# Kernel tuning notes

Measured on AMD Instinct MI355X. Metric: run time of the kernel, lower is better.

Reference implementation:

```python
import math
import jax, jax.numpy as jnp
from jax import lax

D_MODEL = 2048
BATCH = 4
SEQ = 2048
DEPTH = 4

GDN_HEADS = 8
GDN_HEAD_DIM = 128
GDN_WIDTH = GDN_HEADS * GDN_HEAD_DIM
GDN_CONV = 4
GDN_CHUNK = 64
RWKV_HEAD_DIM = 64
RWKV_HEADS = 16
RWKV_WIDTH = RWKV_HEADS * RWKV_HEAD_DIM
RWKV_DECAY_LORA = 96
RWKV_ICLR_LORA = 96
RWKV_SHIFT_COLS = 3 * RWKV_WIDTH + RWKV_DECAY_LORA + RWKV_ICLR_LORA
RWKV_LN_EPS = 64e-5
S5_GROUP = 16
S5_WIDTH = 1024
S5_GROUPS = S5_WIDTH // S5_GROUP
S5_STATE = 64
N_BRANCH = 3
BRANCH_WIDTH = 1024
NORM_EPS = 1e-6

SPLIT_SIZES = (3 * GDN_WIDTH, GDN_WIDTH, GDN_HEADS, GDN_HEADS,
               RWKV_SHIFT_COLS, RWKV_WIDTH,
               S5_WIDTH, S5_WIDTH,
               N_BRANCH * D_MODEL)
IN_COLS = sum(SPLIT_SIZES)


def _split_cols(t, sizes):
    out, start = [], 0
    for s in sizes:
        out.append(t[..., start:start + s])
        start += s
    return out


def rms_norm(x, w, eps=NORM_EPS):
    xf = x.astype(jnp.float32)
    y = xf * lax.rsqrt(jnp.mean(xf * xf, axis=-1, keepdims=True) + eps)
    return (y * w.astype(jnp.float32)).astype(x.dtype)


def l2_normalize(x, eps=1e-6):
    return x * lax.rsqrt(jnp.sum(x * x, axis=-1, keepdims=True) + eps)


def causal_depthwise_conv(x, w):
    k_width, ch = w.shape
    return lax.conv_general_dilated(x, w[:, None, :].astype(x.dtype), window_strides=(1,),
                                    padding=[(k_width - 1, 0)],
                                    dimension_numbers=('NWC', 'WIO', 'NWC'),
                                    feature_group_count=ch)


def _to_chunks(t, n):
    bsz, _, h = t.shape[:3]
    t = t.reshape((bsz, n, GDN_CHUNK, h) + t.shape[3:])
    return t.transpose((1, 0, 3, 2) + tuple(range(4, t.ndim)))


def gated_delta_rule_chunked(q, k, v, beta, g):
    bsz, seq, h, dk = q.shape
    dv = v.shape[-1]
    n = seq // GDN_CHUNK
    q, k, v, beta, g = (_to_chunks(t, n) for t in (q, k, v, beta, g))
    g_cum = jnp.cumsum(g, axis=-1)
    idx = jnp.arange(GDN_CHUNK)
    strict = idx[:, None] > idx[None, :]
    incl = idx[:, None] >= idx[None, :]
    diff = g_cum[..., :, None] - g_cum[..., None, :]
    decay_strict = jnp.exp(jnp.where(strict, diff, -jnp.inf))
    decay_incl = jnp.exp(jnp.where(incl, diff, -jnp.inf))
    k_beta = k * beta[..., None]
    lower = jnp.einsum('nbhcd,nbhsd->nbhcs', k_beta, k) * decay_strict
    eye = jnp.eye(GDN_CHUNK, dtype=q.dtype)
    t_mat = lax.linalg.triangular_solve(eye + lower, jnp.broadcast_to(eye, lower.shape),
                                        left_side=True, lower=True)
    u = jnp.einsum('nbhcs,nbhse->nbhce', t_mat, v * beta[..., None])
    w = jnp.einsum('nbhcs,nbhsd->nbhcd', t_mat, k_beta * jnp.exp(g_cum)[..., None])
    attn = jnp.einsum('nbhcd,nbhsd->nbhcs', q, k) * decay_incl
    q_dec = q * jnp.exp(g_cum)[..., None]
    g_last = g_cum[..., -1]
    k_dec = k * jnp.exp(g_last[..., None] - g_cum)[..., None]

    def step(state, xs):
        q_i, k_i, u_i, w_i, a_i, gl_i = xs
        v_new = u_i - jnp.einsum('bhcd,bhde->bhce', w_i, state)
        o_i = (jnp.einsum('bhcd,bhde->bhce', q_i, state)
               + jnp.einsum('bhcs,bhse->bhce', a_i, v_new))
        state = state * jnp.exp(gl_i)[..., None, None] + jnp.einsum('bhcd,bhce->bhde', k_i, v_new)
        return state, o_i

    s0 = jnp.zeros((bsz, h, dk, dv), jnp.float32)
    _, o = lax.scan(step, s0, (q_dec, k_dec, u, w, attn, g_last))
    return o.transpose(1, 0, 3, 2, 4).reshape(bsz, seq, h, dv)


def gdn_branch(qkv, z, b_logit, a_logit, conv_w, a_log, dt_bias, norm_w):
    bsz, seq, _ = qkv.shape
    qkv = jax.nn.silu(causal_depthwise_conv(qkv, conv_w)).astype(jnp.float32)
    q, k, v = jnp.split(qkv, 3, axis=-1)
    hs = (bsz, seq, GDN_HEADS, GDN_HEAD_DIM)
    q = l2_normalize(q.reshape(hs)) * (GDN_HEAD_DIM ** -0.5)
    k = l2_normalize(k.reshape(hs))
    v = v.reshape(hs)
    beta = jax.nn.sigmoid(b_logit.astype(jnp.float32))
    g = -jnp.exp(a_log.astype(jnp.float32)) * jax.nn.softplus(
        a_logit.astype(jnp.float32) + dt_bias.astype(jnp.float32))
    o = gated_delta_rule_chunked(q, k, v, beta, g)
    o = rms_norm(o, norm_w) * jax.nn.silu(z.astype(jnp.float32).reshape(hs))
    return o.reshape(bsz, seq, GDN_WIDTH)


def rwkv7_scan(r, w, k, v, kk, a):
    bsz, seq, h, n = r.shape

    def step(state, xs):
        r_t, w_t, k_t, v_t, kk_t, a_t = xs
        sa = jnp.einsum('bhvk,bhk->bhv', state, -kk_t)
        state = (state * w_t[:, :, None, :] + sa[..., None] * (kk_t * a_t)[:, :, None, :]
                 + v_t[..., None] * k_t[:, :, None, :])
        return state, jnp.einsum('bhvk,bhk->bhv', state, r_t)

    xs = tuple(t.transpose(1, 0, 2, 3) for t in (r, w, k, v, kk, a))
    s0 = jnp.zeros((bsz, h, n, n), jnp.float32)
    _, y = lax.scan(step, s0, xs)
    return y.transpose(1, 0, 2, 3)


def rwkv7_branch(feat, z, mu, w0, w_up, a0, a_up, k_k, k_a, r_k, lnx_w, lnx_b):
    bsz, seq, _ = feat.shape
    f32 = jnp.float32
    feat = feat.astype(f32)
    prev = jnp.pad(feat[:, :-1], ((0, 0), (1, 0), (0, 0)))
    feat = feat + (prev - feat) * mu.astype(f32)
    r, k, v, wl, al = _split_cols(feat, (RWKV_WIDTH,) * 3 + (RWKV_DECAY_LORA, RWKV_ICLR_LORA))
    w_pre = w0.astype(f32) + jnp.tanh(wl) @ w_up.astype(f32)
    decay = jnp.exp(-jnp.exp(-jax.nn.softplus(-w_pre) - 0.5))
    a = jax.nn.sigmoid(a0.astype(f32) + al @ a_up.astype(f32))
    hs = (bsz, seq, RWKV_HEADS, RWKV_HEAD_DIM)
    kk = l2_normalize((k * k_k.astype(f32)).reshape(hs))
    k = k * (1.0 + (a - 1.0) * k_a.astype(f32))
    r, k, v, a, decay = (t.reshape(hs) for t in (r, k, v, a, decay))
    y = rwkv7_scan(r, decay, k, v, kk, a)
    mean = jnp.mean(y, axis=-1, keepdims=True)
    var = jnp.mean(jnp.square(y - mean), axis=-1, keepdims=True)
    y = ((y - mean) * lax.rsqrt(var + RWKV_LN_EPS) * lnx_w.astype(f32).reshape(RWKV_HEADS, RWKV_HEAD_DIM)
         + lnx_b.astype(f32).reshape(RWKV_HEADS, RWKV_HEAD_DIM))
    y = y + jnp.sum(r * k * r_k.astype(f32), axis=-1, keepdims=True) * v
    y = y * jax.nn.silu(z.astype(f32).reshape(hs))
    return y.reshape(bsz, seq, RWKV_WIDTH)


def s5_branch(u, z, a_re, a_im, log_dt, b_re, b_im, c_re, c_im, d_skip, glu_w, glu_b):
    bsz, seq, _ = u.shape
    f32 = jnp.float32
    u = u.astype(f32)
    ug = u.reshape(bsz, seq, S5_GROUPS, S5_GROUP)
    a_re, a_im, b_re, b_im, c_re, c_im = (t.astype(f32) for t in (a_re, a_im, b_re, b_im, c_re, c_im))
    dt = jnp.exp(log_dt.astype(f32))[:, None]
    mag = jnp.exp(a_re * dt)
    ab_re, ab_im = mag * jnp.cos(a_im * dt), mag * jnp.sin(a_im * dt)
    den = a_re * a_re + a_im * a_im
    coef_re = ((ab_re - 1.0) * a_re + ab_im * a_im) / den
    coef_im = (ab_im * a_re - (ab_re - 1.0) * a_im) / den
    bb_re = coef_re[..., None] * b_re - coef_im[..., None] * b_im
    bb_im = coef_re[..., None] * b_im + coef_im[..., None] * b_re
    bu_re = jnp.einsum('gpc,blgc->blgp', bb_re, ug)
    bu_im = jnp.einsum('gpc,blgc->blgp', bb_im, ug)
    shp = (1, seq, S5_GROUPS, S5_STATE)
    a_re_t = jnp.broadcast_to(ab_re, shp)
    a_im_t = jnp.broadcast_to(ab_im, shp)

    def combine(e1, e2):
        a1r, a1i, b1r, b1i = e1
        a2r, a2i, b2r, b2i = e2
        return (a1r * a2r - a1i * a2i, a1r * a2i + a1i * a2r,
                a2r * b1r - a2i * b1i + b2r, a2r * b1i + a2i * b1r + b2i)

    _, _, s_re, s_im = lax.associative_scan(combine, (a_re_t, a_im_t, bu_re, bu_im), axis=1)
    y = jnp.einsum('gcp,blgp->blgc', c_re, s_re) - jnp.einsum('gcp,blgp->blgc', c_im, s_im)
    y = y.reshape(bsz, seq, S5_WIDTH) + d_skip.astype(f32) * u
    y = jax.nn.gelu(y)
    y = y * jax.nn.sigmoid(y @ glu_w.astype(f32) + glu_b.astype(f32))
    return y * jax.nn.silu(z.astype(f32))


def setup_inputs(seed: int = 0) -> dict:
    key = jax.random.key(seed)
    ks = iter(jax.random.split(key, 40))
    f32 = jnp.float32

    def nrm(shape, s):
        return s * jax.random.normal(next(ks), shape, f32)

    def unif(shape, lo, hi):
        return jax.random.uniform(next(ks), shape, f32, lo, hi)

    gdn_dt = jnp.exp(unif((DEPTH, GDN_HEADS), math.log(1e-3), math.log(1e-1)))
    return {
        "x": nrm((BATCH, SEQ, D_MODEL), 1.0),
        "norm_w": 1.0 + nrm((DEPTH, D_MODEL), 0.02),
        "w_in": nrm((DEPTH, D_MODEL, IN_COLS), D_MODEL ** -0.5),
        "gdn_conv_w": nrm((DEPTH, GDN_CONV, 3 * GDN_WIDTH), GDN_CONV ** -0.5),
        "gdn_a_log": jnp.log(unif((DEPTH, GDN_HEADS), 1.0, 16.0)),
        "gdn_dt_bias": jnp.log(jnp.expm1(gdn_dt)),
        "gdn_norm_w": 1.0 + nrm((DEPTH, GDN_HEAD_DIM), 0.02),
        "rwkv_mu": unif((DEPTH, RWKV_SHIFT_COLS), 0.0, 1.0),
        "rwkv_w0": unif((DEPTH, RWKV_WIDTH), -6.5, -1.5),
        "rwkv_w_up": nrm((DEPTH, RWKV_DECAY_LORA, RWKV_WIDTH), 0.5 * RWKV_DECAY_LORA ** -0.5),
        "rwkv_a0": nrm((DEPTH, RWKV_WIDTH), 0.1),
        "rwkv_a_up": nrm((DEPTH, RWKV_ICLR_LORA, RWKV_WIDTH), 0.5 * RWKV_ICLR_LORA ** -0.5),
        "rwkv_k_k": 0.85 + nrm((DEPTH, RWKV_WIDTH), 0.05),
        "rwkv_k_a": 1.0 + nrm((DEPTH, RWKV_WIDTH), 0.05),
        "rwkv_r_k": nrm((DEPTH, RWKV_HEADS, RWKV_HEAD_DIM), 0.1),
        "rwkv_lnx_w": 1.0 + nrm((DEPTH, RWKV_WIDTH), 0.02),
        "rwkv_lnx_b": nrm((DEPTH, RWKV_WIDTH), 0.02),
        "s5_a_re": -0.5 + nrm((DEPTH, S5_GROUPS, S5_STATE), 0.01),
        "s5_a_im": jnp.pi * jnp.arange(S5_STATE, dtype=f32)[None, None, :] + nrm((DEPTH, S5_GROUPS, S5_STATE), 0.01),
        "s5_log_dt": unif((DEPTH, S5_GROUPS), math.log(1e-3), math.log(1e-1)),
        "s5_b_re": nrm((DEPTH, S5_GROUPS, S5_STATE, S5_GROUP), (2 * S5_GROUP) ** -0.5),
        "s5_b_im": nrm((DEPTH, S5_GROUPS, S5_STATE, S5_GROUP), (2 * S5_GROUP) ** -0.5),
        "s5_c_re": nrm((DEPTH, S5_GROUPS, S5_GROUP, S5_STATE), (2 * S5_STATE) ** -0.5),
        "s5_c_im": nrm((DEPTH, S5_GROUPS, S5_GROUP, S5_STATE), (2 * S5_STATE) ** -0.5),
        "s5_d": nrm((DEPTH, S5_WIDTH), 1.0),
        "s5_glu_w": nrm((DEPTH, S5_WIDTH, S5_WIDTH), S5_WIDTH ** -0.5),
        "s5_glu_b": nrm((DEPTH, S5_WIDTH), 0.02),
# ... rest of the reference not shown
```

## Files before the change

kernel.hip:

```cpp
#include <hip/hip_runtime.h>
#include <hip/hip_cooperative_groups.h>
#include <cstdio>
#include <cstdint>
namespace cg = cooperative_groups;
namespace pg8 {
#define PG8_LAS __attribute__((address_space(3)))
typedef unsigned short bf16_t;
typedef short bf16x8 __attribute__((ext_vector_type(8)));
typedef float f32x4 __attribute__((ext_vector_type(4)));
typedef unsigned u32x4 __attribute__((ext_vector_type(4)));
constexpr int BM = 256, BK = 64, HALF = 128, HTB = HALF * BK * 2  , STAGE_BYTES = 8 * HTB, NXCD = 8, WGM = 8;

__host__ __device__ __forceinline__ int lds_byte(int r, int c) { const int st = (r >> 4) * 2 + (c >> 5), rr = r & 15, cc = c & 31, ob = rr * 64 + cc * 2; return st * 1024 + (ob ^ (((ob >> 9) & 1) << 5)); }
__host__ __device__ __forceinline__ void stage_rc(int b, int& R, int& C) { const int st = b / 1024, sb = b % 1024, swz = sb ^ (((sb >> 9) & 1) << 5); R = (st >> 1) * 16 + swz / 64; C = (st & 1) * 32 + (swz % 64) / 2; }
__host__ __device__ __forceinline__ int perm32(int rho) { const int n = rho >> 4, i = rho & 15; return 8 * (i >> 2) + 4 * n + (i & 3); }

struct Unit { int pm, pn; };
struct Gemm { const bf16_t* A; const bf16_t* Bt; int M, N, K, ld; };

struct StaticOrder {
    int nM, nN, nwg, G, c;
    __host__ __device__ void init(int M, int N, int G_, int c_) { nM = M / BM; nN = N / BM; nwg = nM * nN; G = G_; c = c_; }
    __host__ __device__ bool next(int i, Unit& u) const {
        const long L = (long)i * G + c; if (L >= nwg) return false;
// ... 169 lines not shown
typedef unsigned u32x4 __attribute__((ext_vector_type(4)));
typedef unsigned u32x2 __attribute__((ext_vector_type(2)));
typedef float f32x4 __attribute__((ext_vector_type(4)));
typedef float f32x2 __attribute__((ext_vector_type(2)));
typedef short bf16x8_t __attribute__((ext_vector_type(8)));

constexpr int NBATCH = 4, SEQ = 2048, TOK = NBATCH * SEQ, DM = 2048, DEPTH = 4;
constexpr int NIN = 16592, NINP = 16640;
constexpr int C_GQKV = 0, C_GZ = 3072, C_GB = 4096, C_GA = 4104, C_RF = 4112, C_RZ = 7376, C_SU = 8400, C_SZ = 9424, C_GATE = 10448;
constexpr int NWAVES = 8, NTHREADS = 512;
constexpr int LDS_BYTES = 147456;
constexpr int PH_PER_LAYER = 6, NPHASES = 2 + DEPTH * PH_PER_LAYER;

constexpr size_t MiB = 1u << 20;
constexpr size_t WS_WIN = 0, WS_WGLU = 260 * MiB, WS_WBR = 268 * MiB, WS_WOUT = 316 * MiB, WS_XN = 348 * MiB, WS_PROJ = 380 * MiB;
constexpr size_t WS_GQ = 640 * MiB, WS_GK = 672 * MiB, WS_GV = 704 * MiB, WS_GEG = 736 * MiB, WS_GBE = 737 * MiB, WS_GO = 738 * MiB;
constexpr size_t WS_RR = 770 * MiB, WS_RW = 802 * MiB, WS_RK = 834 * MiB, WS_RV = 866 * MiB, WS_RKK = 898 * MiB, WS_RKA = 930 * MiB, WS_RBON = 962 * MiB, WS_RY = 963 * MiB;
constexpr size_t WS_SY = 995 * MiB, WS_OBR = 1011 * MiB, WS_ACCF = 1059 * MiB, WS_MRG = 1123 * MiB, WS_CTL = 1155 * MiB, WS_LORA = 1156 * MiB, WS_END = 1158 * MiB;
constexpr size_t CTL_SS = 65536, CTL_ZERO_BYTES = CTL_SS + (size_t)DEPTH * TOK * 8;
constexpr int MISC_OFF = 147392;
static_assert((size_t)DEPTH * NINP * DM * 2 == 260 * MiB && (size_t)TOK * NINP * 2 == 260 * MiB, "ws map");

__device__ __forceinline__ unsigned f2bf(float f) { unsigned u = __builtin_bit_cast(unsigned, f); return (u + 0x7fffu + ((u >> 16) & 1u)) >> 16; }
__device__ __forceinline__ unsigned pk2(float lo, float hi) { return f2bf(lo) | (f2bf(hi) << 16); }
__device__ __forceinline__ float bflo(unsigned w) { return __builtin_bit_cast(float, w << 16); }
__device__ __forceinline__ float bfhi(unsigned w) { return __builtin_bit_cast(float, w & 0xffff0000u); }
__device__ __forceinline__ float bf1(bf16 h) { return __builtin_bit_cast(float, (unsigned)h << 16); }
__device__ __forceinline__ float sigmoidf_(float x) { return __builtin_amdgcn_rcpf(1.f + __expf(-x)); }
__device__ __forceinline__ float siluf_(float x) { return x * __builtin_amdgcn_rcpf(1.f + __expf(-x)); }
__device__ __forceinline__ float softplusf_(float x) { return x > 20.f ? x : log1pf(expf(x)); }
__device__ __forceinline__ float gelu_tanh(float y) { const float t = 0.7978845608028654f * (y + 0.044715f * y * y * y); const float th = 1.f - 2.f * __builtin_amdgcn_rcpf(1.f + __expf(2.f * t)); return 0.5f * y * (1.f + th); }
template <int CTRL> __device__ __forceinline__ float dppf(float v) { return __builtin_bit_cast(float, __builtin_amdgcn_update_dpp(0, __builtin_bit_cast(int, v), CTRL, 0xF, 0xF, true)); }
__device__ __forceinline__ float allred8(float v) { v += dppf<0xB1>(v); v += dppf<0x4E>(v); v += dppf<0x141>(v); return v; }
__device__ __forceinline__ float allred16(float v) { v = allred8(v); v += dppf<0x140>(v); return v; }
__device__ __forceinline__ float wave_sum(float v) {
#pragma unroll
    for (int o = 1; o < 64; o <<= 1) v += __shfl_xor(v, o);
    return v;
}
__device__ __forceinline__ void unpack8(const u32x4 w, float (&f)[8]) { f[0] = bflo(w.x); f[1] = bfhi(w.x); f[2] = bflo(w.y); f[3] = bfhi(w.y); f[4] = bflo(w.z); f[5] = bfhi(w.z); f[6] = bflo(w.w); f[7] = bfhi(w.w); }
__device__ __forceinline__ u32x4 pack8(const float (&f)[8]) { u32x4 w; w.x = pk2(f[0], f[1]); w.y = pk2(f[2], f[3]); w.z = pk2(f[4], f[5]); w.w = pk2(f[6], f[7]); return w; }

namespace pg8 {
struct EpiGlu {
    static constexpr bool PERM = true, AFTER_DRAIN = false;
    const bf16* Y1; const bf16* PROJ; const float* bias; bf16* O;
    __device__ __forceinline__ void operator()(const f32x4 (&acc)[2][2][4][2], const Unit& u, int wr, int wc, int fr, int fq) const {
        int row0 = u.pm * BM + wr * 64 + fr, col0 = u.pn * BM + wc * 32 + 8 * fq;
        asm volatile("" : "+v"(row0), "+v"(col0));
#pragma unroll
        for (int bj = 0; bj < 2; ++bj) {
            const int col = col0 + bj * HALF;
            const f32x4 b0 = *(const f32x4*)(bias + col), b1 = *(const f32x4*)(bias + col + 4);
#pragma unroll
            for (int ai = 0; ai < 2; ++ai)
#pragma unroll
                for (int m = 0; m < 4; ++m) {
                    const size_t row = (size_t)(row0 + ai * HALF + m * 16);
                    const u32x4 y8 = *(const u32x4*)(Y1 + row * 1024 + col), z8 = *(const u32x4*)(PROJ + row * NINP + C_SZ + col);
                    float y[8], z[8], o[8]; unpack8(y8, y); unpack8(z8, z);
                    const f32x4 v0 = acc[ai][bj][m][0] + b0, v1 = acc[ai][bj][m][1] + b1;
                    const float a[8] = {v0[0], v0[1], v0[2], v0[3], v1[0], v1[1], v1[2], v1[3]};
#pragma unroll
                    for (int e = 0; e < 8; ++e) o[e] = y[e] * sigmoidf_(a[e]) * siluf_(z[e]);
                    *(u32x4*)(O + row * 1024 + col) = pack8(o);
                    asm volatile("" ::: "memory");
                }
        }
    }
};
struct EpiBranch {
    static constexpr bool PERM = true, AFTER_DRAIN = false;
    const bf16* PROJ; const float* gate_b; bf16* ACC; bf16* MRG;
    __device__ __forceinline__ void operator()(const f32x4 (&acc)[2][2][4][2], const Unit& u, int wr, int wc, int fr, int fq) const {
        const int br = u.pm >> 5, pm = u.pm & 31, pn = u.pn & 7;
        int row0 = pm * BM + wr * 64 + fr, col0 = pn * BM + wc * 32 + 8 * fq;
        asm volatile("" : "+v"(row0), "+v"(col0));
        bf16* dst = br < 2 ? ACC : MRG;
#pragma unroll
        for (int bj = 0; bj < 2; ++bj) {
            const int col = col0 + bj * HALF;
            const f32x4 g0 = *(const f32x4*)(gate_b + br * DM + col), g1 = *(const f32x4*)(gate_b + br * DM + col + 4);
            const float gb[8] = {g0[0], g0[1], g0[2], g0[3], g1[0], g1[1], g1[2], g1[3]};
#pragma unroll
            for (int ai = 0; ai < 2; ++ai)
#pragma unroll
                for (int m = 0; m < 4; ++m) {
                    const size_t row = (size_t)(row0 + ai * HALF + m * 16);
                    const u32x4 l8 = *(const u32x4*)(PROJ + row * NINP + C_GATE + br * DM + col);
                    float gl[8], o[8]; unpack8(l8, gl);
                    const f32x4 v0 = acc[ai][bj][m][0], v1 = acc[ai][bj][m][1];
                    const float a[8] = {v0[0], v0[1], v0[2], v0[3], v1[0], v1[1], v1[2], v1[3]};
#pragma unroll
                    for (int e = 0; e < 8; ++e) o[e] = sigmoidf_(gl[e] + gb[e]) * a[e];
                    if (br > 0) { float p[8]; unpack8(*(const u32x4*)(ACC + row * DM + col), p);
#pragma unroll
                        for (int e = 0; e < 8; ++e) o[e] += p[e]; }
                    *(u32x4*)(dst + row * DM + col) = pack8(o);
                    asm volatile("" ::: "memory");
                }
        }
    }
};
struct EpiResid {
    static constexpr bool PERM = true, AFTER_DRAIN = false;
    const float* base; float* out; bf16* xn; const float* nw; unsigned long long* ss;
    __device__ __forceinline__ void operator()(const f32x4 (&acc)[2][2][4][2], const Unit& u, int wr, int wc, int fr, int fq) const {
        int row0 = u.pm * BM + wr * 64 + fr, col0 = u.pn * BM + wc * 32 + 8 * fq;
        asm volatile("" : "+v"(row0), "+v"(col0));
#pragma unroll
        for (int ai = 0; ai < 2; ++ai)
#pragma unroll
            for (int m = 0; m < 4; ++m) {
                const int row = row0 + ai * HALF + m * 16; float sq = 0.f;
#pragma unroll
                for (int bj = 0; bj < 2; ++bj) {
                    const size_t off = (size_t)row * DM + col0 + bj * HALF;
                    const f32x4 o0 = *(const f32x4*)(base + off) + acc[ai][bj][m][0], o1 = *(const f32x4*)(base + off + 4) + acc[ai][bj][m][1];
                    *(f32x4*)(out + off) = o0; *(f32x4*)(out + off + 4) = o1;
                    if (xn) { const f32x4 w0 = *(const f32x4*)(nw + col0 + bj * HALF), w1 = *(const f32x4*)(nw + col0 + bj * HALF + 4);
                        sq += (o0.x * o0.x + o0.y * o0.y) + (o0.z * o0.z + o0.w * o0.w) + (o1.x * o1.x + o1.y * o1.y) + (o1.z * o1.z + o1.w * o1.w);
                        u32x4 p; p.x = pk2(o0.x * w0.x, o0.y * w0.y); p.y = pk2(o0.z * w0.z, o0.w * w0.w); p.z = pk2(o1.x * w1.x, o1.y * w1.y); p.w = pk2(o1.z * w1.z, o1.w * w1.w);
                        *(u32x4*)(xn + off) = p; }
                }
                if (xn) { sq += __shfl_xor(sq, 16); sq += __shfl_xor(sq, 32); if (fq == 0) atomicAdd(ss + row, (unsigned long long)(sq * 65536.f + 0.5f)); }
                asm volatile("" ::: "memory");
            }
    }
};
struct EpiBf16Rs {
    static constexpr bool PERM = true, AFTER_DRAIN = false;
    bf16* O; int ldc; const unsigned long long* ss;
    __device__ __forceinline__ void operator()(const f32x4 (&acc)[2][2][4][2], const Unit& u, int wr, int wc, int fr, int fq) const {
        int row0 = u.pm * BM + wr * 64 + fr, col0 = u.pn * BM + wc * 32 + 8 * fq;
        asm volatile("" : "+v"(row0), "+v"(col0));
#pragma unroll
        for (int ai = 0; ai < 2; ++ai)
#pragma unroll
            for (int m = 0; m < 4; ++m) { const int row = row0 + ai * HALF + m * 16; const float rs = 1.f / sqrtf((float)ss[row] * (1.f / (65536.f * DM)) + 1e-6f);
                bf16* rowp = O + (size_t)row * ldc + col0;
#pragma unroll
                for (int bj = 0; bj < 2; ++bj) { const f32x4 v0 = acc[ai][bj][m][0] * rs, v1 = acc[ai][bj][m][1] * rs;
                    u32x4 w; w.x = cvt_pk_bf16(v0[0], v0[1]); w.y = cvt_pk_bf16(v0[2], v0[3]); w.z = cvt_pk_bf16(v1[0], v1[1]); w.w = cvt_pk_bf16(v1[2], v1[3]);
                    *(u32x4*)(rowp + bj * HALF) = w; } }
    }
};
struct BranchOrder {
    StaticOrder base;
    __device__ bool next(int i, Unit& u) const { Unit t; const int r = i / 3, br = i - 3 * r; if (!base.next(r, t)) return false; u.pm = br * 32 + t.pm; u.pn = br * 8 + t.pn; return true; }
    __device__ __forceinline__ void a_ready(const Unit&) const {}
// ... 200 lines not shown
    for (int tile = F.vcu; tile < TOK / 16; tile += F.G) {
        __syncthreads();
        for (int e = F.tid; e < 16 * 192; e += NTHREADS) {
            const int tl = e / 192, i = e - tl * 192; const size_t tok = (size_t)tile * 16 + tl;
            const float cur = bf1(PROJ[tok * NINP + C_RF + 3072 + i]);
            const float prv = (tok & (SEQ - 1)) ? bf1(PROJ[(tok - 1) * NINP + C_RF + 3072 + i]) : 0.f;
            const float m = cur + (prv - cur) * mu[3072 + i];
            if (i < 96) A1[tl * AROW + i] = (bf16)f2bf(tanhf(m)); else A2[tl * AROW + i - 96] = (bf16)f2bf(m);
        }
        __syncthreads();
        {
            const int row = F.lane & 15, quad = F.lane >> 4;
            bf16x8_t fw[3], fa[3];
#pragma unroll
            for (int ks = 0; ks < 3; ++ks) { fw[ks] = *(const LAS bf16x8_t*)(A1 + row * AROW + 32 * ks + 8 * quad); fa[ks] = *(const LAS bf16x8_t*)(A2 + row * AROW + 32 * ks + 8 * quad); }
#pragma unroll 2
            for (int nt = 0; nt < 8; ++nt) {
                const int n = 128 * F.wave + 16 * nt + row;
                f32x4 aw = {0.f, 0.f, 0.f, 0.f}, aa = {0.f, 0.f, 0.f, 0.f};
#pragma unroll
                for (int ks = 0; ks < 3; ++ks) {
                    const bf16x8_t bw = *(const bf16x8_t*)(LTw + (size_t)n * 96 + 32 * ks + 8 * quad), ba = *(const bf16x8_t*)(LTa + (size_t)n * 96 + 32 * ks + 8 * quad);
                    aw = __builtin_amdgcn_mfma_f32_16x16x32_bf16(fw[ks], bw, aw, 0, 0, 0); aa = __builtin_amdgcn_mfma_f32_16x16x32_bf16(fa[ks], ba, aa, 0, 0, 0);
                }
#pragma unroll
                for (int r = 0; r < 4; ++r) { LW[(4 * quad + r) * 1024 + n] = aw[r]; LA[(4 * quad + r) * 1024 + n] = aa[r]; }
            }
        }
        __syncthreads();
        unsigned rw[17][3];
#pragma unroll
        for (int tl = 0; tl < 17; ++tl) { const size_t tok = (size_t)tile * 16 + tl - 1; const bool ok = tl > 0 || ((tok + 1) & (SEQ - 1)) != 0;
            const bf16* cp = PROJ + tok * NINP + C_RF + c;
#pragma unroll
            for (int q = 0; q < 3; ++q) rw[tl][q] = ok ? *(const unsigned*)(cp + 1024 * q) : 0u; }
#pragma unroll
        for (int tl = 0; tl < 16; ++tl) {
            const size_t tok = (size_t)tile * 16 + tl; const bool hp = (tok & (SEQ - 1)) != 0;
            const unsigned cr = rw[tl + 1][0], ck = rw[tl + 1][1], cv = rw[tl + 1][2];
            const unsigned pr = hp ? rw[tl][0] : 0u, pk = hp ? rw[tl][1] : 0u, pv = hp ? rw[tl][2] : 0u;
            float r1, k1, v1; const float r0 = mix2(cr, pr, mur.x, mur.y, r1), k0 = mix2(ck, pk, muk.x, muk.y, k1), v0 = mix2(cv, pv, muv.x, muv.y, v1);
            const f32x2 lw = *(const LAS f32x2*)(LW + tl * 1024 + c), la = *(const LAS f32x2*)(LA + tl * 1024 + c);
            const float wp0 = w0v.x + lw.x, wp1 = w0v.y + lw.y;
            const float d0 = __expf(-0.6065306597126334f * sigmoidf_(wp0)), d1 = __expf(-0.6065306597126334f * sigmoidf_(wp1));
            const float aa0 = sigmoidf_(a0v.x + la.x), aa1 = sigmoidf_(a0v.y + la.y);
            const float q0 = k0 * kkv.x, q1 = k1 * kkv.y;
            float ss = q0 * q0 + q1 * q1;
#pragma unroll
            for (int o = 1; o < 32; o <<= 1) ss += __shfl_xor(ss, o);
            const float rn = rsqrtf(ss + 1e-6f); const float n0 = q0 * rn, n1 = q1 * rn;
            const float km0 = k0 * (1.f + (aa0 - 1.f) * kav.x), km1 = k1 * (1.f + (aa1 - 1.f) * kav.y);
            float bo = r0 * km0 * rkv.x + r1 * km1 * rkv.y;
#pragma unroll
            for (int o = 1; o < 32; o <<= 1) bo += __shfl_xor(bo, o);
            const size_t off = tok * 1024 + c;
            *(unsigned*)((bf16*)RR + off) = pk2(r0, r1); *(f32x2*)(RW + off) = (f32x2){d0, d1}; *(unsigned*)((bf16*)RK + off) = pk2(km0, km1); *(unsigned*)((bf16*)RV + off) = pk2(v0, v1);
            *(f32x2*)(RKK + off) = (f32x2){-n0, -n1}; *(unsigned*)((bf16*)RKA + off) = pk2(n0 * aa0, n1 * aa1);
            if ((F.lane & 31) == 0) RBON[tok * 16 + (c >> 6)] = bo;
        }
    }
}

#ifndef SCM
#define SCM 7
#endif
#ifndef REPM
#define REPM 0
#endif
constexpr int CH = 32;
#define WFENCE() do { __builtin_amdgcn_fence(__ATOMIC_RELEASE, "wavefront"); __builtin_amdgcn_wave_barrier(); __builtin_amdgcn_fence(__ATOMIC_ACQUIRE, "wavefront"); } while (0)

struct GStep { f32x4 k0, k1, q0, q1; float v, eg, be; };
constexpr int G_BUF = 2 * CH * 128 + CH * 32 + 2 * CH;
__device__ __forceinline__ void gdn_lds(GStep& s, const LAS float* buf, int st, int rg, int colL) {
    s.k0 = *(const LAS f32x4*)(buf + st * 128 + rg * 4); s.k1 = *(const LAS f32x4*)(buf + st * 128 + 64 + rg * 4);
    s.q0 = *(const LAS f32x4*)(buf + CH * 128 + st * 128 + rg * 4); s.q1 = *(const LAS f32x4*)(buf + CH * 128 + st * 128 + 64 + rg * 4);
    s.v = buf[2 * CH * 128 + st * 32 + colL]; s.eg = buf[2 * CH * 128 + CH * 32 + st]; s.be = buf[2 * CH * 128 + CH * 32 + CH + st];
}
__device__ __forceinline__ void gdn_step(const GStep& s, f32x2 (&S)[4], LAS float* ob, bool wr) {
    const f32x2 k01 = s.k0.xy, k23 = s.k0.zw, k45 = s.k1.xy, k67 = s.k1.zw;
    const f32x2 a2 = (k01 * S[0] + k23 * S[1]) + (k45 * S[2] + k67 * S[3]);
    const float ks = allred16(a2.x + a2.y);
    const float cc = s.be * (s.v - s.eg * ks);
    S[0] = S[0] * s.eg + k01 * cc; S[1] = S[1] * s.eg + k23 * cc; S[2] = S[2] * s.eg + k45 * cc; S[3] = S[3] * s.eg + k67 * cc;
    const f32x2 o2 = (s.q0.xy * S[0] + s.q0.zw * S[1]) + (s.q1.xy * S[2] + s.q1.zw * S[3]);
    const float o = allred16(o2.x + o2.y);
    if (wr) *ob = o;
}
struct GStage { u32x4 k, q, v; float e; };
__device__ __forceinline__ void gdn_gload(GStage& g, const bf16* GK, const bf16* GQ, const bf16* GV, const float* GEG, const float* GBE, int t0, int tid) {
    { const int st = tid >> 4, f8 = tid & 15; g.k = *(const u32x4*)(GK + (size_t)(t0 + st) * 1024 + 8 * f8); g.q = *(const u32x4*)(GQ + (size_t)(t0 + st) * 1024 + 8 * f8); }
    { const int i = tid & 127; g.v = *(const u32x4*)(GV + (size_t)(t0 + (i >> 2)) * 1024 + 8 * (i & 3)); }
    { const int i = tid & 63; const float* p = (i < 32 ? GEG : GBE); g.e = p[(size_t)(t0 + (i & 31)) * 8]; }
// ... 72 lines not shown
    const bool wr = cq == 0;
    RStage g;
    rwkv_gload(g, RW, RN, RA, RKp, RRp, RV, 0, F.tid); rwkv_gstore(g, lb, F.tid);
    __syncthreads();
    for (int c = 0; c < SEQ / CH; ++c) {
        const LAS float* buf = lb + (c & 1) * R_BUF; LAS float* ob = obase + (c & 1) * (CH * 32) + rowL;
        if (c + 1 < SEQ / CH) rwkv_gload(g, RW, RN, RA, RKp, RRp, RV, (c + 1) * CH, F.tid);
        RStep R0, R1, R2, R3;
        rwkv_lds(R0, buf, 0, cq, rowL); rwkv_lds(R1, buf, 1, cq, rowL);
#pragma unroll 1
        for (int s = 0; s < CH; s += 4) {
            rwkv_lds(R2, buf, s + 2, cq, rowL); rwkv_step(R0, S, ob + s * 32, wr);
            rwkv_lds(R3, buf, s + 3, cq, rowL); rwkv_step(R1, S, ob + (s + 1) * 32, wr);
            rwkv_lds(R0, buf, (s + 4) & (CH - 1), cq, rowL); rwkv_step(R2, S, ob + (s + 2) * 32, wr);
            rwkv_lds(R1, buf, (s + 5) & (CH - 1), cq, rowL); rwkv_step(R3, S, ob + (s + 3) * 32, wr);
        }
        if (c + 1 < SEQ / CH) rwkv_gstore(g, lb + ((c + 1) & 1) * R_BUF, F.tid);
        __syncthreads();
        if (F.tid < 256) *(f32x4*)(RY + (size_t)(c * CH + (F.tid >> 3)) * 1024 + 4 * (F.tid & 7)) = *(const LAS f32x4*)(obase + (c & 1) * (CH * 32) + 4 * F.tid);
    }
}

constexpr int S5_SROW = 136;
constexpr int S5_WAVE_B = 16 * S5_SROW * 2 + 1024;
__device__ __forceinline__ void s5_block(const Ctx& F, const Args& a, int l, int it) {
    const int b = it >> 6, g = it & 63, p = F.lane, tl = F.lane >> 4, c = F.lane & 15, w = F.wave;
    const bf16* PROJ = (const bf16*)(F.ws + WS_PROJ); bf16* SY = (bf16*)(F.ws + WS_SY);
    LAS float* se = (LAS float*)F.lds;
    LAS unsigned char* wb = F.lds + 4096 + w * S5_WAVE_B;
    LAS bf16* sbuf = (LAS bf16*)wb; LAS float* uall = (LAS float*)(wb + 16 * S5_SROW * 2);
    const size_t gp = ((size_t)l * 64 + g) * 64 + p;
    const float dt = expf(a.in[19][l * 64 + g]); const float are = a.in[17][gp], aim = a.in[18][gp];
    const float mag = expf(are * dt), abr = mag * cosf(aim * dt), abi = mag * sinf(aim * dt);
    const float den = are * are + aim * aim, cr = ((abr - 1.f) * are + abi * aim) / den, ci = (abi * are - (abr - 1.f) * aim) / den;
    float Bre[16], Bim[16];
#pragma unroll
    for (int q = 0; q < 4; ++q) { const f32x4 br = *(const f32x4*)(a.in[20] + gp * 16 + 4 * q), bi = *(const f32x4*)(a.in[21] + gp * 16 + 4 * q);
#pragma unroll
        for (int e = 0; e < 4; ++e) { Bre[4 * q + e] = cr * br[e] - ci * bi[e]; Bim[4 * q + e] = cr * bi[e] + ci * br[e]; } }
    bf16x8_t Cf[4];
    { const size_t cb = (((size_t)l * 64 + g) * 16 + c) * 64;
#pragma unroll
      for (int m = 0; m < 4; ++m) { const int k0 = 32 * m + 8 * tl; const float* src = (k0 < 64 ? a.in[22] + cb + k0 : a.in[23] + cb + (k0 - 64)); const float sg = k0 < 64 ? 1.f : -1.f;
          const f32x4 x0 = *(const f32x4*)src, x1 = *(const f32x4*)(src + 4);
          u32x4 pk; pk.x = pk2(sg * x0.x, sg * x0.y); pk.y = pk2(sg * x0.z, sg * x0.w); pk.z = pk2(sg * x1.x, sg * x1.y); pk.w = pk2(sg * x1.z, sg * x1.w);
          Cf[m] = __builtin_bit_cast(bf16x8_t, pk); } }
    const float dsk = a.in[24][l * 1024 + g * 16 + c];
    const int tw = 256 * w;
    const bf16* up = PROJ + ((size_t)b * SEQ + tw) * NINP + C_SU + g * 16;
    float sr = 0.f, si = 0.f;
    {
        bf16 ucur = up[(size_t)tl * NINP + c], unxt = up[(size_t)(4 + tl) * NINP + c];
        for (int t = 0; t < 256; t += 4) {
            uall[F.lane] = bf1(ucur);
            WFENCE();
            const int tn = (t + 8 < 256) ? t + 8 : t;
            const bf16 unn = up[(size_t)(tn + tl) * NINP + c];
#pragma unroll
            for (int j = 0; j < 4; ++j) {
                float br = 0.f, bi = 0.f;
#pragma unroll
                for (int q = 0; q < 4; ++q) { const f32x4 u4 = *(const LAS f32x4*)(uall + j * 16 + 4 * q);
#pragma unroll
                    for (int e = 0; e < 4; ++e) { br += Bre[4 * q + e] * u4[e]; bi += Bim[4 * q + e] * u4[e]; } }
                const float nr = abr * sr - abi * si + br, ni = abr * si + abi * sr + bi; sr = nr; si = ni;
            }
            WFENCE();
            ucur = unxt; unxt = unn;
        }
    }
    se[w * 128 + p] = sr; se[w * 128 + 64 + p] = si;
    __syncthreads();
    {
        float pr = abr, pi = abi;
#pragma unroll
        for (int i = 0; i < 8; ++i) { const float nr = pr * pr - pi * pi, ni = 2.f * pr * pi; pr = nr; pi = ni; }
        sr = 0.f; si = 0.f;
        for (int j = 0; j < w; ++j) { const float er = se[j * 128 + p], ei = se[j * 128 + 64 + p]; const float nr = pr * sr - pi * si + er, ni = pr * si + pi * sr + ei; sr = nr; si = ni; }
    }
    {
        bf16 ucur = up[(size_t)tl * NINP + c], unxt = up[(size_t)(4 + tl) * NINP + c];
        for (int t = 0; t < 256; t += 16) {
#pragma unroll
            for (int sub = 0; sub < 4; ++sub) {
                uall[sub * 64 + F.lane] = bf1(ucur);
                WFENCE();
                const int tn = (t + 4 * sub + 8 < 256) ? t + 4 * sub + 8 : t + 4 * sub;
                const bf16 unn = up[(size_t)(tn + tl) * NINP + c];
#pragma unroll
                for (int j = 0; j < 4; ++j) {
                    float br = 0.f, bi = 0.f;
#pragma unroll
                    for (int q = 0; q < 4; ++q) { const f32x4 u4 = *(const LAS f32x4*)(uall + sub * 64 + j * 16 + 4 * q);
#pragma unroll
                        for (int e = 0; e < 4; ++e) { br += Bre[4 * q + e] * u4[e]; bi += Bim[4 * q + e] * u4[e]; } }
                    const float nr = abr * sr - abi * si + br, ni = abr * si + abi * sr + bi; sr = nr; si = ni;
                    sbuf[(sub * 4 + j) * S5_SROW + p] = (bf16)f2bf(sr); sbuf[(sub * 4 + j) * S5_SROW + 64 + p] = (bf16)f2bf(si);
                }
                ucur = unxt; unxt = unn;
            }
            WFENCE();
            f32x4 acc = {0.f, 0.f, 0.f, 0.f};
#pragma unroll
            for (int m = 0; m < 4; ++m) { const bf16x8_t af = *(const LAS bf16x8_t*)(sbuf + c * S5_SROW + 32 * m + 8 * tl);
                acc = __builtin_amdgcn_mfma_f32_16x16x32_bf16(af, Cf[m], acc, 0, 0, 0); }
#pragma unroll
            for (int r = 0; r < 4; ++r) { const int st = 4 * tl + r; const float y = acc[r] + dsk * uall[st * 16 + c];
                SY[((size_t)b * SEQ + tw + t + st) * 1024 + g * 16 + c] = (bf16)f2bf(gelu_tanh(y)); }
            WFENCE();
        }
    }
    __syncthreads();
}

__device__ __forceinline__ void scan_phase(const Ctx& F, const Args& a, int l) {
    for (int r5 = 0; r5 < 1 + ((REPM >> 9) & 1); ++r5) for (int vb = F.vcu; vb < 256; vb += F.G) s5_block(F, a, l, vb);
    for (int rg_ = 0; rg_ < 1 + ((REPM >> 10) & 1); ++rg_) for (int vb = F.vcu; vb < 256; vb += F.G) {
        if (vb < 128) { gdn_block(F, vb); if (REPM & 2048) gdn_block(F, vb); }
        else { rwkv_block(F, vb - 128); if (REPM & 4096) rwkv_block(F, vb - 128); }
    }
}

__device__ __forceinline__ void post_phase(const Ctx& F, const Args& a, int l, int gw, int ngw) {
    const bf16* PROJ = (const bf16*)(F.ws + WS_PROJ); bf16* OBR = (bf16*)(F.ws + WS_OBR);
    const float* GO = (const float*)(F.ws + WS_GO); const float* RY = (const float*)(F.ws + WS_RY); const float* RV = (const float*)(F.ws + WS_RV); const float* RBON = (const float*)(F.ws + WS_RBON);
    const int c0 = 16 * F.lane;
    float nw[16], lw[16], lb[16];
#pragma unroll
    for (int e = 0; e < 16; ++e) { nw[e] = a.in[6][l * 128 + (c0 & 127) + e]; lw[e] = a.in[15][l * 1024 + c0 + e]; lb[e] = a.in[16][l * 1024 + c0 + e]; }
    for (int tok = gw; tok < TOK; tok += ngw) {
        { float o[16];
#pragma unroll
          for (int q = 0; q < 4; ++q) { const f32x4 v = *(const f32x4*)(GO + (size_t)tok * 1024 + c0 + 4 * q); o[4 * q] = v.x; o[4 * q + 1] = v.y; o[4 * q + 2] = v.z; o[4 * q + 3] = v.w; }
          float ss = 0.f;
// ... 130 lines not shown
```

Before: 6.154 ms.

## Use MFMA for S5 input projection, prefetch epilogue loads, hardware bf16 pack

```diff
diff --git a/kernel.hip b/kernel.hip
--- a/kernel.hip
+++ b/kernel.hip
@@ -215,7 +215,7 @@
 static_assert((size_t)DEPTH * NINP * DM * 2 == 260 * MiB && (size_t)TOK * NINP * 2 == 260 * MiB, "ws map");
 
 __device__ __forceinline__ unsigned f2bf(float f) { unsigned u = __builtin_bit_cast(unsigned, f); return (u + 0x7fffu + ((u >> 16) & 1u)) >> 16; }
-__device__ __forceinline__ unsigned pk2(float lo, float hi) { return f2bf(lo) | (f2bf(hi) << 16); }
+__device__ __forceinline__ unsigned pk2(float lo, float hi) { unsigned r; asm("v_cvt_pk_bf16_f32 %0, %1, %2" : "=v"(r) : "v"(lo), "v"(hi)); return r; }
 __device__ __forceinline__ float bflo(unsigned w) { return __builtin_bit_cast(float, w << 16); }
 __device__ __forceinline__ float bfhi(unsigned w) { return __builtin_bit_cast(float, w & 0xffff0000u); }
 __device__ __forceinline__ float bf1(bf16 h) { return __builtin_bit_cast(float, (unsigned)h << 16); }
@@ -241,24 +241,25 @@
     __device__ __forceinline__ void operator()(const f32x4 (&acc)[2][2][4][2], const Unit& u, int wr, int wc, int fr, int fq) const {
         int row0 = u.pm * BM + wr * 64 + fr, col0 = u.pn * BM + wc * 32 + 8 * fq;
         asm volatile("" : "+v"(row0), "+v"(col0));
-#pragma unroll
-        for (int bj = 0; bj < 2; ++bj) {
-            const int col = col0 + bj * HALF;
-            const f32x4 b0 = *(const f32x4*)(bias + col), b1 = *(const f32x4*)(bias + col + 4);
-#pragma unroll
-            for (int ai = 0; ai < 2; ++ai)
-#pragma unroll
-                for (int m = 0; m < 4; ++m) {
-                    const size_t row = (size_t)(row0 + ai * HALF + m * 16);
-                    const u32x4 y8 = *(const u32x4*)(Y1 + row * 1024 + col), z8 = *(const u32x4*)(PROJ + row * NINP + C_SZ + col);
-                    float y[8], z[8], o[8]; unpack8(y8, y); unpack8(z8, z);
-                    const f32x4 v0 = acc[ai][bj][m][0] + b0, v1 = acc[ai][bj][m][1] + b1;
-                    const float a[8] = {v0[0], v0[1], v0[2], v0[3], v1[0], v1[1], v1[2], v1[3]};
-#pragma unroll
-                    for (int e = 0; e < 8; ++e) o[e] = y[e] * sigmoidf_(a[e]) * siluf_(z[e]);
-                    *(u32x4*)(O + row * 1024 + col) = pack8(o);
-                    asm volatile("" ::: "memory");
-                }
+        f32x4 bb[2][2];
+#pragma unroll
+        for (int bj = 0; bj < 2; ++bj) { bb[bj][0] = *(const f32x4*)(bias + col0 + bj * HALF); bb[bj][1] = *(const f32x4*)(bias + col0 + bj * HALF + 4); }
+        u32x4 yc = *(const u32x4*)(Y1 + (size_t)row0 * 1024 + col0), zc = *(const u32x4*)(PROJ + (size_t)row0 * NINP + C_SZ + col0);
+#pragma unroll
+        for (int it = 0; it < 16; ++it) {
+            const int bj = it >> 3, ai = (it >> 2) & 1, m = it & 3;
+            const size_t row = (size_t)(row0 + ai * HALF + m * 16); const int col = col0 + bj * HALF;
+            u32x4 yn = yc, zn = zc;
+            if (it + 1 < 16) { const int nb = (it + 1) >> 3, na = ((it + 1) >> 2) & 1, nm = (it + 1) & 3; const size_t nrow = (size_t)(row0 + na * HALF + nm * 16); const int ncol = col0 + nb * HALF;
+                yn = *(const u32x4*)(Y1 + nrow * 1024 + ncol); zn = *(const u32x4*)(PROJ + nrow * NINP + C_SZ + ncol); }
+            float y[8], z[8], o[8]; unpack8(yc, y); unpack8(zc, z);
+            const f32x4 v0 = acc[ai][bj][m][0] + bb[bj][0], v1 = acc[ai][bj][m][1] + bb[bj][1];
+            const float a[8] = {v0[0], v0[1], v0[2], v0[3], v1[0], v1[1], v1[2], v1[3]};
+#pragma unroll
+            for (int e = 0; e < 8; ++e) o[e] = y[e] * sigmoidf_(a[e]) * siluf_(z[e]);
+            *(u32x4*)(O + row * 1024 + col) = pack8(o);
+            yc = yn; zc = zn;
+            asm volatile("" ::: "memory");
         }
     }
 };
@@ -270,28 +271,28 @@
         int row0 = pm * BM + wr * 64 + fr, col0 = pn * BM + wc * 32 + 8 * fq;
         asm volatile("" : "+v"(row0), "+v"(col0));
         bf16* dst = br < 2 ? ACC : MRG;
-#pragma unroll
-        for (int bj = 0; bj < 2; ++bj) {
-            const int col = col0 + bj * HALF;
-            const f32x4 g0 = *(const f32x4*)(gate_b + br * DM + col), g1 = *(const f32x4*)(gate_b + br * DM + col + 4);
-            const float gb[8] = {g0[0], g0[1], g0[2], g0[3], g1[0], g1[1], g1[2], g1[3]};
-#pragma unroll
-            for (int ai = 0; ai < 2; ++ai)
-#pragma unroll
-                for (int m = 0; m < 4; ++m) {
-                    const size_t row = (size_t)(row0 + ai * HALF + m * 16);
-                    const u32x4 l8 = *(const u32x4*)(PROJ + row * NINP + C_GATE + br * DM + col);
-                    float gl[8], o[8]; unpack8(l8, gl);
-                    const f32x4 v0 = acc[ai][bj][m][0], v1 = acc[ai][bj][m][1];
-                    const float a[8] = {v0[0], v0[1], v0[2], v0[3], v1[0], v1[1], v1[2], v1[3]};
-#pragma unroll
-                    for (int e = 0; e < 8; ++e) o[e] = sigmoidf_(gl[e] + gb[e]) * a[e];
-                    if (br > 0) { float p[8]; unpack8(*(const u32x4*)(ACC + row * DM + col), p);
-#pragma unroll
-                        for (int e = 0; e < 8; ++e) o[e] += p[e]; }
-                    *(u32x4*)(dst + row * DM + col) = pack8(o);
-                    asm volatile("" ::: "memory");
-                }
+        const bf16* gl = PROJ + C_GATE + br * DM;
+        f32x4 gb[2][2];
+#pragma unroll
+        for (int bj = 0; bj < 2; ++bj) { gb[bj][0] = *(const f32x4*)(gate_b + br * DM + col0 + bj * HALF); gb[bj][1] = *(const f32x4*)(gate_b + br * DM + col0 + bj * HALF + 4); }
+        const u32x4 zero = {0u, 0u, 0u, 0u};
+        u32x4 lc = *(const u32x4*)(gl + (size_t)row0 * NINP + col0), pc = br > 0 ? *(const u32x4*)(ACC + (size_t)row0 * DM + col0) : zero;
+#pragma unroll
+        for (int it = 0; it < 16; ++it) {
+            const int bj = it >> 3, ai = (it >> 2) & 1, m = it & 3;
+            const size_t row = (size_t)(row0 + ai * HALF + m * 16); const int col = col0 + bj * HALF;
+            u32x4 ln = lc, pn_ = pc;
+            if (it + 1 < 16) { const int nb = (it + 1) >> 3, na = ((it + 1) >> 2) & 1, nm = (it + 1) & 3; const size_t nrow = (size_t)(row0 + na * HALF + nm * 16); const int ncol = col0 + nb * HALF;
+                ln = *(const u32x4*)(gl + nrow * NINP + ncol); pn_ = br > 0 ? *(const u32x4*)(ACC + nrow * DM + ncol) : zero; }
+            float g[8], p[8], o[8]; unpack8(lc, g); unpack8(pc, p);
+            const f32x4 v0 = acc[ai][bj][m][0], v1 = acc[ai][bj][m][1];
+            const float a[8] = {v0[0], v0[1], v0[2], v0[3], v1[0], v1[1], v1[2], v1[3]};
+            const float gbv[8] = {gb[bj][0][0], gb[bj][0][1], gb[bj][0][2], gb[bj][0][3], gb[bj][1][0], gb[bj][1][1], gb[bj][1][2], gb[bj][1][3]};
+#pragma unroll
+            for (int e = 0; e < 8; ++e) o[e] = sigmoidf_(g[e] + gbv[e]) * a[e] + p[e];
+            *(u32x4*)(dst + row * DM + col) = pack8(o);
+            lc = ln; pc = pn_;
+            asm volatile("" ::: "memory");
         }
     }
 };
@@ -301,24 +302,37 @@
     __device__ __forceinline__ void operator()(const f32x4 (&acc)[2][2][4][2], const Unit& u, int wr, int wc, int fr, int fq) const {
         int row0 = u.pm * BM + wr * 64 + fr, col0 = u.pn * BM + wc * 32 + 8 * fq;
         asm volatile("" : "+v"(row0), "+v"(col0));
-#pragma unroll
-        for (int ai = 0; ai < 2; ++ai)
-#pragma unroll
-            for (int m = 0; m < 4; ++m) {
-                const int row = row0 + ai * HALF + m * 16; float sq = 0.f;
-#pragma unroll
-                for (int bj = 0; bj < 2; ++bj) {
-                    const size_t off = (size_t)row * DM + col0 + bj * HALF;
-                    const f32x4 o0 = *(const f32x4*)(base + off) + acc[ai][bj][m][0], o1 = *(const f32x4*)(base + off + 4) + acc[ai][bj][m][1];
-                    *(f32x4*)(out + off) = o0; *(f32x4*)(out + off + 4) = o1;
-                    if (xn) { const f32x4 w0 = *(const f32x4*)(nw + col0 + bj * HALF), w1 = *(const f32x4*)(nw + col0 + bj * HALF + 4);
-                        sq += (o0.x * o0.x + o0.y * o0.y) + (o0.z * o0.z + o0.w * o0.w) + (o1.x * o1.x + o1.y * o1.y) + (o1.z * o1.z + o1.w * o1.w);
-                        u32x4 p; p.x = pk2(o0.x * w0.x, o0.y * w0.y); p.y = pk2(o0.z * w0.z, o0.w * w0.w); p.z = pk2(o1.x * w1.x, o1.y * w1.y); p.w = pk2(o1.z * w1.z, o1.w * w1.w);
-                        *(u32x4*)(xn + off) = p; }
-                }
-                if (xn) { sq += __shfl_xor(sq, 16); sq += __shfl_xor(sq, 32); if (fq == 0) atomicAdd(ss + row, (unsigned long long)(sq * 65536.f + 0.5f)); }
-                asm volatile("" ::: "memory");
+        f32x4 ww[2][2];
+#pragma unroll
+        for (int bj = 0; bj < 2; ++bj) { ww[bj][0] = *(const f32x4*)(nw + col0 + bj * HALF); ww[bj][1] = *(const f32x4*)(nw + col0 + bj * HALF + 4); }
+        f32x4 bc[2][2];
+#pragma unroll
+        for (int bj = 0; bj < 2; ++bj) { const size_t off = (size_t)row0 * DM + col0 + bj * HALF; bc[bj][0] = *(const f32x4*)(base + off); bc[bj][1] = *(const f32x4*)(base + off + 4); }
+#pragma unroll
+        for (int it = 0; it < 8; ++it) {
+            const int ai = it >> 2, m = it & 3; const int row = row0 + ai * HALF + m * 16;
+            f32x4 bn[2][2];
+#pragma unroll
+            for (int bj = 0; bj < 2; ++bj) { bn[bj][0] = bc[bj][0]; bn[bj][1] = bc[bj][1]; }
+            if (it + 1 < 8) { const int nrow = row0 + ((it + 1) >> 2) * HALF + ((it + 1) & 3) * 16;
+#pragma unroll
+                for (int bj = 0; bj < 2; ++bj) { const size_t off = (size_t)nrow * DM + col0 + bj * HALF; bn[bj][0] = *(const f32x4*)(base + off); bn[bj][1] = *(const f32x4*)(base + off + 4); } }
+            float sq = 0.f;
+#pragma unroll
+            for (int bj = 0; bj < 2; ++bj) {
+                const size_t off = (size_t)row * DM + col0 + bj * HALF;
+                const f32x4 o0 = bc[bj][0] + acc[ai][bj][m][0], o1 = bc[bj][1] + acc[ai][bj][m][1];
+                *(f32x4*)(out + off) = o0; *(f32x4*)(out + off + 4) = o1;
+                if (xn) { const f32x4 w0 = ww[bj][0], w1 = ww[bj][1];
+                    sq += (o0.x * o0.x + o0.y * o0.y) + (o0.z * o0.z + o0.w * o0.w) + (o1.x * o1.x + o1.y * o1.y) + (o1.z * o1.z + o1.w * o1.w);
+                    u32x4 p; p.x = pk2(o0.x * w0.x, o0.y * w0.y); p.y = pk2(o0.z * w0.z, o0.w * w0.w); p.z = pk2(o1.x * w1.x, o1.y * w1.y); p.w = pk2(o1.z * w1.z, o1.w * w1.w);
+                    *(u32x4*)(xn + off) = p; }
             }
+            if (xn) { sq += __shfl_xor(sq, 16); sq += __shfl_xor(sq, 32); if (fq == 0) atomicAdd(ss + row, (unsigned long long)(sq * 65536.f + 0.5f)); }
+#pragma unroll
+            for (int bj = 0; bj < 2; ++bj) { bc[bj][0] = bn[bj][0]; bc[bj][1] = bn[bj][1]; }
+            asm volatile("" ::: "memory");
+        }
     }
 };
 struct EpiBf16Rs {
@@ -565,6 +579,7 @@
                 for (int ks = 0; ks < 3; ++ks) {
                     const bf16x8_t bw = *(const bf16x8_t*)(LTw + (size_t)n * 96 + 32 * ks + 8 * quad), ba = *(const bf16x8_t*)(LTa + (size_t)n * 96 + 32 * ks + 8 * quad);
                     aw = __builtin_amdgcn_mfma_f32_16x16x32_bf16(fw[ks], bw, aw, 0, 0, 0); aa = __builtin_amdgcn_mfma_f32_16x16x32_bf16(fa[ks], ba, aa, 0, 0, 0);
+                    asm volatile("" :: "v"(bw), "v"(ba));
                 }
 #pragma unroll
                 for (int r = 0; r < 4; ++r) { LW[(4 * quad + r) * 1024 + n] = aw[r]; LA[(4 * quad + r) * 1024 + n] = aa[r]; }
@@ -611,7 +626,7 @@
 #define REPM 0
 #endif
 constexpr int CH = 32;
-#define WFENCE() do { __builtin_amdgcn_fence(__ATOMIC_RELEASE, "wavefront"); __builtin_amdgcn_wave_barrier(); __builtin_amdgcn_fence(__ATOMIC_ACQUIRE, "wavefront"); } while (0)
+#define WFENCE() do { __builtin_amdgcn_fence(__ATOMIC_RELEASE, "wavefront"); asm volatile("s_waitcnt lgkmcnt(0)" ::: "memory"); __builtin_amdgcn_wave_barrier(); __builtin_amdgcn_fence(__ATOMIC_ACQUIRE, "wavefront"); } while (0)
 
 struct GStep { f32x4 k0, k1, q0, q1; float v, eg, be; };
 constexpr int G_BUF = 2 * CH * 128 + CH * 32 + 2 * CH;
@@ -730,22 +745,33 @@
 }
 
 constexpr int S5_SROW = 136;
-constexpr int S5_WAVE_B = 16 * S5_SROW * 2 + 1024;
+constexpr int S5_BROW = 20;
+constexpr int S5_WAVE_B = 16 * S5_SROW * 2 + 1024 + 128 * S5_BROW * 4;
 __device__ __forceinline__ void s5_block(const Ctx& F, const Args& a, int l, int it) {
     const int b = it >> 6, g = it & 63, p = F.lane, tl = F.lane >> 4, c = F.lane & 15, w = F.wave;
     const bf16* PROJ = (const bf16*)(F.ws + WS_PROJ); bf16* SY = (bf16*)(F.ws + WS_SY);
     LAS float* se = (LAS float*)F.lds;
     LAS unsigned char* wb = F.lds + 4096 + w * S5_WAVE_B;
-    LAS bf16* sbuf = (LAS bf16*)wb; LAS float* uall = (LAS float*)(wb + 16 * S5_SROW * 2);
-    const size_t gp = ((size_t)l * 64 + g) * 64 + p;
-    const float dt = expf(a.in[19][l * 64 + g]); const float are = a.in[17][gp], aim = a.in[18][gp];
-    const float mag = expf(are * dt), abr = mag * cosf(aim * dt), abi = mag * sinf(aim * dt);
-    const float den = are * are + aim * aim, cr = ((abr - 1.f) * are + abi * aim) / den, ci = (abi * are - (abr - 1.f) * aim) / den;
-    float Bre[16], Bim[16];
-#pragma unroll
-    for (int q = 0; q < 4; ++q) { const f32x4 br = *(const f32x4*)(a.in[20] + gp * 16 + 4 * q), bi = *(const f32x4*)(a.in[21] + gp * 16 + 4 * q);
-#pragma unroll
-        for (int e = 0; e < 4; ++e) { Bre[4 * q + e] = cr * br[e] - ci * bi[e]; Bim[4 * q + e] = cr * bi[e] + ci * br[e]; } }
+    LAS bf16* sbuf = (LAS bf16*)wb; LAS float* uall = (LAS float*)(wb + 16 * S5_SROW * 2); LAS float* BU = uall + 256;
+    const float dt = expf(a.in[19][l * 64 + g]);
+    float abr, abi;
+    {   const size_t gp = ((size_t)l * 64 + g) * 64 + p; const float are = a.in[17][gp], aim = a.in[18][gp]; const float mag = expf(are * dt); abr = mag * cosf(aim * dt); abi = mag * sinf(aim * dt); }
+    bf16x8_t Bf[8];
+    {   const int hl = tl >> 1, c0 = 8 * (tl & 1);
+#pragma unroll
+        for (int jj = 0; jj < 4; ++jj) {
+            const size_t gp2 = ((size_t)l * 64 + g) * 64 + 16 * jj + c; const float are = a.in[17][gp2], aim = a.in[18][gp2];
+            const float mag = expf(are * dt), ar = mag * cosf(aim * dt), ai = mag * sinf(aim * dt);
+            const float den = are * are + aim * aim, cr = ((ar - 1.f) * are + ai * aim) / den, ci = (ai * are - (ar - 1.f) * aim) / den;
+            const f32x4 r0 = *(const f32x4*)(a.in[20] + gp2 * 16 + c0), r1 = *(const f32x4*)(a.in[20] + gp2 * 16 + c0 + 4), i0 = *(const f32x4*)(a.in[21] + gp2 * 16 + c0), i1 = *(const f32x4*)(a.in[21] + gp2 * 16 + c0 + 4);
+            const float br[8] = {r0.x, r0.y, r0.z, r0.w, r1.x, r1.y, r1.z, r1.w}, bi[8] = {i0.x, i0.y, i0.z, i0.w, i1.x, i1.y, i1.z, i1.w};
+            float vr[8], vi[8];
+#pragma unroll
+            for (int e = 0; e < 8; ++e) { const float xr = cr * br[e] - ci * bi[e], xi = cr * bi[e] + ci * br[e];
+                const float hr = bflo(pk2(xr, 0.f)), hi = bflo(pk2(xi, 0.f)); vr[e] = hl ? xr - hr : hr; vi[e] = hl ? xi - hi : hi; }
+            Bf[jj] = __builtin_bit_cast(bf16x8_t, pack8(vr)); Bf[4 + jj] = __builtin_bit_cast(bf16x8_t, pack8(vi));
+        }
+    }
     bf16x8_t Cf[4];
     { const size_t cb = (((size_t)l * 64 + g) * 16 + c) * 64;
 #pragma unroll
@@ -755,26 +781,25 @@
           Cf[m] = __builtin_bit_cast(bf16x8_t, pk); } }
     const float dsk = a.in[24][l * 1024 + g * 16 + c];
     const int tw = 256 * w;
-    const bf16* up = PROJ + ((size_t)b * SEQ + tw) * NINP + C_SU + g * 16;
+    const bf16* up = PROJ + ((size_t)b * SEQ + tw + c) * NINP + C_SU + g * 16 + 8 * (tl & 1);
     float sr = 0.f, si = 0.f;
+#define S5_BU(UF) do { const bf16x8_t af_ = __builtin_bit_cast(bf16x8_t, UF); \
+        _Pragma("unroll") for (int j = 0; j < 8; ++j) { const f32x4 z_ = {0.f, 0.f, 0.f, 0.f}; const f32x4 d_ = __builtin_amdgcn_mfma_f32_16x16x32_bf16(af_, Bf[j], z_, 0, 0, 0); \
+            *(LAS f32x4*)(BU + (16 * j + c) * S5_BROW + 4 * tl) = d_; } asm volatile("" :: "v"(af_)); } while (0)
     {
-        bf16 ucur = up[(size_t)tl * NINP + c], unxt = up[(size_t)(4 + tl) * NINP + c];
-        for (int t = 0; t < 256; t += 4) {
-            uall[F.lane] = bf1(ucur);
+        u32x4 ucur = *(const u32x4*)up;
+        for (int t = 0; t < 256; t += 16) {
+            const u32x4 unxt = *(const u32x4*)(up + (size_t)((t + 16 < 256) ? t + 16 : t) * NINP);
+            S5_BU(ucur);
             WFENCE();
-            const int tn = (t + 8 < 256) ? t + 8 : t;
-            const bf16 unn = up[(size_t)(tn + tl) * NINP + c];
-#pragma unroll
-            for (int j = 0; j < 4; ++j) {
-                float br = 0.f, bi = 0.f;
-#pragma unroll
-                for (int q = 0; q < 4; ++q) { const f32x4 u4 = *(const LAS f32x4*)(uall + j * 16 + 4 * q);
-#pragma unroll
-                    for (int e = 0; e < 4; ++e) { br += Bre[4 * q + e] * u4[e]; bi += Bim[4 * q + e] * u4[e]; } }
-                const float nr = abr * sr - abi * si + br, ni = abr * si + abi * sr + bi; sr = nr; si = ni;
-            }
+            float br_[16], bi_[16];
+#pragma unroll
+            for (int q = 0; q < 4; ++q) { const f32x4 x = *(const LAS f32x4*)(BU + p * S5_BROW + 4 * q), y = *(const LAS f32x4*)(BU + (64 + p) * S5_BROW + 4 * q);
+                br_[4 * q] = x.x; br_[4 * q + 1] = x.y; br_[4 * q + 2] = x.z; br_[4 * q + 3] = x.w; bi_[4 * q] = y.x; bi_[4 * q + 1] = y.y; bi_[4 * q + 2] = y.z; bi_[4 * q + 3] = y.w; }
+#pragma unroll
+            for (int s = 0; s < 16; ++s) { const float nr = abr * sr - abi * si + br_[s], ni = abr * si + abi * sr + bi_[s]; sr = nr; si = ni; }
             WFENCE();
-            ucur = unxt; unxt = unn;
+            ucur = unxt;
         }
     }
     se[w * 128 + p] = sr; se[w * 128 + 64 + p] = si;
@@ -787,37 +812,32 @@
         for (int j = 0; j < w; ++j) { const float er = se[j * 128 + p], ei = se[j * 128 + 64 + p]; const float nr = pr * sr - pi * si + er, ni = pr * si + pi * sr + ei; sr = nr; si = ni; }
     }
     {
-        bf16 ucur = up[(size_t)tl * NINP + c], unxt = up[(size_t)(4 + tl) * NINP + c];
+        u32x4 ucur = *(const u32x4*)up;
         for (int t = 0; t < 256; t += 16) {
-#pragma unroll
-            for (int sub = 0; sub < 4; ++sub) {
-                uall[sub * 64 + F.lane] = bf1(ucur);
-                WFENCE();
-                const int tn = (t + 4 * sub + 8 < 256) ? t + 4 * sub + 8 : t + 4 * sub;
-                const bf16 unn = up[(size_t)(tn + tl) * NINP + c];
-#pragma unroll
-                for (int j = 0; j < 4; ++j) {
-                    float br = 0.f, bi = 0.f;
-#pragma unroll
-                    for (int q = 0; q < 4; ++q) { const f32x4 u4 = *(const LAS f32x4*)(uall + sub * 64 + j * 16 + 4 * q);
-#pragma unroll
-                        for (int e = 0; e < 4; ++e) { br += Bre[4 * q + e] * u4[e]; bi += Bim[4 * q + e] * u4[e]; } }
-                    const float nr = abr * sr - abi * si + br, ni = abr * si + abi * sr + bi; sr = nr; si = ni;
-                    sbuf[(sub * 4 + j) * S5_SROW + p] = (bf16)f2bf(sr); sbuf[(sub * 4 + j) * S5_SROW + 64 + p] = (bf16)f2bf(si);
-                }
-                ucur = unxt; unxt = unn;
-            }
+            const u32x4 unxt = *(const u32x4*)(up + (size_t)((t + 16 < 256) ? t + 16 : t) * NINP);
+            S5_BU(ucur);
+            if (tl < 2) { float uf[8]; unpack8(ucur, uf); *(LAS f32x4*)(uall + c * 16 + 8 * tl) = (f32x4){uf[0], uf[1], uf[2], uf[3]}; *(LAS f32x4*)(uall + c * 16 + 8 * tl + 4) = (f32x4){uf[4], uf[5], uf[6], uf[7]}; }
+            WFENCE();
+            float br_[16], bi_[16];
+#pragma unroll
+            for (int q = 0; q < 4; ++q) { const f32x4 x = *(const LAS f32x4*)(BU + p * S5_BROW + 4 * q), y = *(const LAS f32x4*)(BU + (64 + p) * S5_BROW + 4 * q);
+                br_[4 * q] = x.x; br_[4 * q + 1] = x.y; br_[4 * q + 2] = x.z; br_[4 * q + 3] = x.w; bi_[4 * q] = y.x; bi_[4 * q + 1] = y.y; bi_[4 * q + 2] = y.z; bi_[4 * q + 3] = y.w; }
+#pragma unroll
+            for (int s = 0; s < 16; ++s) { const float nr = abr * sr - abi * si + br_[s], ni = abr * si + abi * sr + bi_[s]; sr = nr; si = ni;
+                const unsigned pk = pk2(sr, si); sbuf[s * S5_SROW + p] = (bf16)(pk & 0xffffu); sbuf[s * S5_SROW + 64 + p] = (bf16)(pk >> 16); }
             WFENCE();
             f32x4 acc = {0.f, 0.f, 0.f, 0.f};
 #pragma unroll
             for (int m = 0; m < 4; ++m) { const bf16x8_t af = *(const LAS bf16x8_t*)(sbuf + c * S5_SROW + 32 * m + 8 * tl);
-                acc = __builtin_amdgcn_mfma_f32_16x16x32_bf16(af, Cf[m], acc, 0, 0, 0); }
+                acc = __builtin_amdgcn_mfma_f32_16x16x32_bf16(af, Cf[m], acc, 0, 0, 0); asm volatile("" :: "v"(af)); }
 #pragma unroll
             for (int r = 0; r < 4; ++r) { const int st = 4 * tl + r; const float y = acc[r] + dsk * uall[st * 16 + c];
-                SY[((size_t)b * SEQ + tw + t + st) * 1024 + g * 16 + c] = (bf16)f2bf(gelu_tanh(y)); }
+                SY[((size_t)b * SEQ + tw + t + st) * 1024 + g * 16 + c] = (bf16)(pk2(gelu_tanh(y), 0.f) & 0xffffu); }
             WFENCE();
-        }
-    }
+            ucur = unxt;
+        }
+    }
+#undef S5_BU
     __syncthreads();
 }
 
```

After: 5.883 ms (median of 2 runs). 4.4% less time.
